# Performance work log

Measured on AMD Instinct MI355X. Metric: run time of the kernel, lower is better.

Reference implementation:

```python
import math
import jax, jax.numpy as jnp
from jax import lax

D_MODEL = 1024
BATCH = 16
SEQ = 256
DEPTH = 2
DEC_BATCH = 2
DEC_SEQ = 4096
PAST_LEN = 256

GRID_W = 64
HY_CH = D_MODEL // 2
FILT_BANDS = 16
FILT_EMB = 1 + 2 * FILT_BANDS
FILT_ORDER = 64
FAST_DECAY_PCT = 0.3
SLOW_DECAY_PCT = 1.5
DECAY_TARGET = 1e-2
MAX_DECAY = math.log(DECAY_TARGET) / FAST_DECAY_PCT
MIN_DECAY = math.log(DECAY_TARGET) / SLOW_DECAY_PCT
SHORT_CONV = 3
MLA_HEADS = 4
QK_NOPE = 128
QK_ROPE = 64
V_HEAD = 128
Q_LORA = D_MODEL // 4
KV_LORA = D_MODEL // 8
ROPE_THETA = 10000.0
Q_BLOCK = 128
FN_GROUPS = 8
FN_GROUP_CH = D_MODEL // FN_GROUPS
D_FF = 4 * D_MODEL
ALPHA = (2 * DEPTH) ** 0.25
BETA = (8 * DEPTH) ** -0.25
LN_EPS = 1e-5
RMS_EPS = 1e-6
W_IN0 = 3 * HY_CH + Q_LORA + KV_LORA + QK_ROPE
MIX_OUT0 = HY_CH + MLA_HEADS * V_HEAD


def layer_norm_plain(x):
    xf = x.astype(jnp.float32)
    mu = jnp.mean(xf, axis=-1, keepdims=True)
    var = jnp.mean(jnp.square(xf - mu), axis=-1, keepdims=True)
    return (xf - mu) * lax.rsqrt(var + LN_EPS)


def layer_norm(x, g, b):
    y = layer_norm_plain(x) * g.astype(jnp.float32) + b.astype(jnp.float32)
    return y.astype(x.dtype)


def rms_norm(x, g):
    xf = x.astype(jnp.float32)
    y = xf * lax.rsqrt(jnp.mean(jnp.square(xf), axis=-1, keepdims=True) + RMS_EPS)
    return (y * g.astype(jnp.float32)).astype(x.dtype)


def modulation(cond, w, b):
    m = jax.nn.silu(cond) @ w + b
    return jnp.split(m[:, None, :], 6, axis=-1)


def adaln(x, shift, scale):
    return (layer_norm_plain(x) * (1.0 + scale.astype(jnp.float32)) + shift.astype(jnp.float32)).astype(x.dtype)


def post_residual(x, out, gate, g, b):
    return layer_norm(ALPHA * x + gate * out, g, b)


def short_conv3(x, w, b):
    xp = jnp.pad(x, ((0, 0), (1, 1), (0, 0)))
    return xp[:, :-2] * w[0] + xp[:, 1:-1] * w[1] + xp[:, 2:] * w[2] + b


def hyena_filters(L, w1, b1, freq, w2, b2, w3):
    f32 = jnp.float32
    t = jnp.linspace(0.0, 1.0, L, dtype=f32)[:, None]
    w_ang = 2.0 * math.pi * jnp.arange(L, dtype=f32) / L
    bands = jnp.linspace(1e-4, FILT_BANDS - 1, FILT_BANDS, dtype=f32)
    ang = w_ang[:, None] * bands[None, :]
    z = jnp.concatenate([t, jnp.cos(ang), -jnp.sin(ang)], axis=-1)
    fr = freq.astype(f32)
    h = jnp.sin(fr * (z @ w1.astype(f32) + b1.astype(f32)))
    h = jnp.sin(fr * (h @ w2.astype(f32) + b2.astype(f32)))
    h = h @ w3.astype(f32)
    deltas = jnp.abs(jnp.linspace(MIN_DECAY, MAX_DECAY, HY_CH, dtype=f32))
    decay = jnp.exp(-t * deltas[None, :])
    h = h.reshape(L, 2, HY_CH) * decay[:, None, :]
    h = h / jnp.sum(jnp.abs(h), axis=(0, 1), keepdims=True)
    return h[:, 0], h[:, 1]


def long_conv_bidir(u, h_fwd, h_bwd, skip):
    L = u.shape[1]
    uf = u.astype(jnp.float32)
    k = jnp.concatenate([h_fwd, jnp.zeros((1, HY_CH), jnp.float32), h_bwd[1:][::-1]], axis=0)
    U = jnp.fft.rfft(uf, n=2 * L, axis=1)
    K = jnp.fft.rfft(k, n=2 * L, axis=0)
    y = jnp.fft.irfft(U * K[None], n=2 * L, axis=1)[:, :L]
    return y + uf * skip.astype(jnp.float32)


def hyena_mixer(p, conv_w, conv_b, hf_w1, hf_b1, hf_freq, hf_w2, hf_b2, hf_w3, hf_skip):
    L = p.shape[1]
    p = short_conv3(p, conv_w, conv_b)
    x0, x1, v = jnp.split(p, 3, axis=-1)
    h_fwd, h_bwd = hyena_filters(L, hf_w1, hf_b1, hf_freq, hf_w2, hf_b2, hf_w3)
    v = long_conv_bidir(v * x1, h_fwd, h_bwd, hf_skip).astype(p.dtype)
    return v * x0


def grid_rope_tables(L):
    rows = L // GRID_W
    f32 = jnp.float32
    row = jnp.repeat(jnp.arange(rows, dtype=f32), GRID_W)
    col = jnp.tile(jnp.arange(GRID_W, dtype=f32), rows)
    half = QK_ROPE // 2
    inv = 1.0 / (ROPE_THETA ** (jnp.arange(0, half, 2, dtype=f32) / half))
    ar = row[:, None] * inv[None, :]
    ac = col[:, None] * inv[None, :]
    ang = jnp.stack([ar, ar, ac, ac], axis=1).reshape(L, QK_ROPE)
    return jnp.cos(ang), jnp.sin(ang)


def apply_rope(x, cos, sin):
    xs = x.reshape(x.shape[:-1] + (2, 2, QK_ROPE // 4))
    x1, x2 = xs[..., 0, :], xs[..., 1, :]
    rot = jnp.stack([-x2, x1], axis=-2).reshape(x.shape)
    return (x * cos + rot * sin).astype(x.dtype)


def block_attention(q, k, v):
    b, lq, h, dk = q.shape
    nb = lq // Q_BLOCK
    scale = 1.0 / math.sqrt(dk)
    qb = q.reshape(b, nb, Q_BLOCK, h, dk).transpose(1, 0, 2, 3, 4)

    def attend(q_blk):
        s = jnp.einsum('bqhd,bkhd->bhqk', q_blk, k).astype(jnp.float32) * scale
        p = jax.nn.softmax(s, axis=-1)
        return jnp.einsum('bhqk,bkhd->bqhd', p.astype(v.dtype), v)

    ob = lax.map(attend, qb)
    return ob.transpose(1, 0, 2, 3, 4).reshape(b, lq, h, v.shape[-1])


def mla_query(q_c, q_norm, q_up):
    b, l, _ = q_c.shape
    q = (rms_norm(q_c, q_norm) @ q_up).reshape(b, l, MLA_HEADS, QK_NOPE + QK_ROPE)
    return q[..., :QK_NOPE], q[..., QK_NOPE:]


def mla_attend(q_nope, q_pe, kv_n, k_pe, kv_up):
    b, lk, _ = kv_n.shape
    kv = (kv_n @ kv_up).reshape(b, lk, MLA_HEADS, QK_NOPE + V_HEAD)
    k_nope, v = kv[..., :QK_NOPE], kv[..., QK_NOPE:]
    k_rope = jnp.broadcast_to(k_pe[:, :, None, :], (b, lk, MLA_HEADS, QK_ROPE)).astype(k_nope.dtype)
    k = jnp.concatenate([k_nope, k_rope], axis=-1)
    q = jnp.concatenate([q_nope, q_pe.astype(q_nope.dtype)], axis=-1)
    o = block_attention(q, k, v)
    return o.reshape(o.shape[0], o.shape[1], MLA_HEADS * V_HEAD)


def ab_front(x, mods, w_in, hyena_p):
    h = adaln(x, mods[0], mods[1])
    z = h @ w_in
    hy, q_c, kv_c, k_pe = jnp.split(z, [3 * HY_CH, 3 * HY_CH + Q_LORA, 3 * HY_CH + Q_LORA + KV_LORA], axis=-1)
    y_hy = hyena_mixer(hy, *hyena_p)
    return y_hy, q_c, kv_c, k_pe


def layer_ab_context(x, mods, w_in, hyena_p, mla_p, w_out, g, b):
    q_norm, q_up, kv_norm, kv_up = mla_p
    y_hy, q_c, kv_c, k_pe = ab_front(x, mods, w_in, hyena_p)
    q_nope, q_pe = mla_query(q_c, q_norm, q_up)
    kv_n = rms_norm(kv_c, kv_norm)
    y_mla = mla_attend(q_nope, q_pe, kv_n, k_pe, kv_up)
    out = jnp.concatenate([y_hy, y_mla.astype(y_hy.dtype)], axis=-1) @ w_out
    return post_residual(x, out, mods[2], g, b), kv_n, k_pe


def layer_ab_latent(x, mods, ctx_ckv, ctx_krope, w_in, hyena_p, mla_p, w_out, g, b):
    q_norm, q_up, kv_norm, kv_up = mla_p
    L = x.shape[1]
    y_hy, q_c, kv_c, k_pe = ab_front(x, mods, w_in, hyena_p)
    cos, sin = grid_rope_tables(L)
    q_nope, q_pe = mla_query(q_c, q_norm, q_up)
    q_pe = apply_rope(q_pe, cos[None, :, None, :], sin[None, :, None, :])
    k_pe = apply_rope(k_pe, cos[None], sin[None])
    kv_n = rms_norm(kv_c, kv_norm)
    kv_all = jnp.concatenate([kv_n, ctx_ckv.astype(kv_n.dtype)], axis=1)
    kpe_all = jnp.concatenate([k_pe, ctx_krope.astype(k_pe.dtype)], axis=1)
    y_mla = mla_attend(q_nope, q_pe, kv_all, kpe_all, kv_up)
    out = jnp.concatenate([y_hy, y_mla.astype(y_hy.dtype)], axis=-1) @ w_out
    return post_residual(x, out, mods[2], g, b)


def fourier_mix(h):
    b, l, d = h.shape
    hg = h.astype(jnp.float32).reshape(b, l, FN_GROUPS, FN_GROUP_CH)
    y = jnp.fft.fft2(hg, axes=(1, 3), norm='ortho').real
    return y.reshape(b, l, d).astype(h.dtype)


def layer_c(x, mods, w_out, g, b):
    h = adaln(x, mods[0], mods[1])
    out = fourier_mix(h) @ w_out
    return post_residual(x, out, mods[2], g, b)


def channel_mixer(x, mods, w1, w2, g, b):
    h = adaln(x, mods[3], mods[4])
    out = jnp.square(jax.nn.relu(h @ w1)) @ w2
    return post_residual(x, out, mods[5], g, b)


def setup_inputs(seed: int = 0) -> dict:
    key = jax.random.key(seed)
    ks = iter(jax.random.split(key, 48))
    f32 = jnp.float32

    def nrm(shape, scale):
        return jax.random.normal(next(ks), shape, f32) * scale

    def gain(n):
        return 1.0 + nrm((n,), 0.02)

    d = D_MODEL
    inp = {}
    inp['x_prompt'] = nrm((BATCH, SEQ, d), 1.0)
    inp['x_sample'] = nrm((DEC_BATCH, DEC_SEQ, d), 1.0)
    inp['cache_l0_ckv'] = nrm((DEC_BATCH, PAST_LEN, KV_LORA), 1.0)
    inp['cache_l0_krope'] = nrm((DEC_BATCH, PAST_LEN, QK_ROPE), 1.0)
    inp['c'] = nrm((DEC_BATCH, d), 1.0)
    inp['c_ctx'] = nrm((d,), 1.0)
    inp['l0_ada_w'] = nrm((d, 6 * d), d ** -0.5)
    inp['l0_ada_b'] = nrm((6 * d,), 0.02)
    inp['l0_w_in'] = nrm((d, W_IN0), d ** -0.5)
    inp['l0_conv_w'] = nrm((SHORT_CONV, 3 * HY_CH), SHORT_CONV ** -0.5)
    inp['l0_conv_b'] = nrm((3 * HY_CH,), 0.02)
    inp['l0_hf_w1'] = nrm((FILT_EMB, FILT_ORDER), FILT_EMB ** -0.5)
    inp['l0_hf_b1'] = nrm((FILT_ORDER,), 0.1)
    inp['l0_hf_freq'] = 1.0 + nrm((FILT_ORDER,), 0.1)
    inp['l0_hf_w2'] = nrm((FILT_ORDER, FILT_ORDER), FILT_ORDER ** -0.5)
    inp['l0_hf_b2'] = nrm((FILT_ORDER,), 0.1)
    inp['l0_hf_w3'] = nrm((FILT_ORDER, 2 * HY_CH), FILT_ORDER ** -0.5)
    inp['l0_hf_skip'] = nrm((HY_CH,), 0.5)
    inp['l0_q_norm'] = gain(Q_LORA)
    inp['l0_q_up'] = nrm((Q_LORA, MLA_HEADS * (QK_NOPE + QK_ROPE)), Q_LORA ** -0.5)
    inp['l0_kv_norm'] = gain(KV_LORA)
    inp['l0_kv_up'] = nrm((KV_LORA, MLA_HEADS * (QK_NOPE + V_HEAD)), KV_LORA ** -0.5)
    inp['l0_w_out'] = nrm((MIX_OUT0, d), BETA * MIX_OUT0 ** -0.5)
    inp['l0_ln1_g'] = gain(d)
    inp['l0_ln1_b'] = nrm((d,), 0.02)
    inp['l0_mlp_w1'] = nrm((d, D_FF), d ** -0.5)
    inp['l0_mlp_w2'] = nrm((D_FF, d), BETA * D_FF ** -0.5)
    inp['l0_ln2_g'] = gain(d)
    inp['l0_ln2_b'] = nrm((d,), 0.02)
    inp['l1_ada_w'] = nrm((d, 6 * d), d ** -0.5)
    inp['l1_ada_b'] = nrm((6 * d,), 0.02)
    inp['l1_w_out'] = nrm((d, d), BETA * d ** -0.5)
    inp['l1_ln1_g'] = gain(d)
    inp['l1_ln1_b'] = nrm((d,), 0.02)
    inp['l1_mlp_w1'] = nrm((d, D_FF), d ** -0.5)
    inp['l1_mlp_w2'] = nrm((D_FF, d), BETA * D_FF ** -0.5)
    inp['l1_ln2_g'] = gain(d)
    inp['l1_ln2_b'] = nrm((d,), 0.02)
    return inp


# ... rest of the reference not shown
```

## Files before the change

kernel.hip:

```cpp
#include <hip/hip_runtime.h>
#include <hip/hip_bf16.h>
#include <cstdio>
#include <cstdint>
#include <cmath>
namespace pg8 {
#define PG8_LAS __attribute__((address_space(3)))
typedef unsigned short bf16_t;
typedef short bf16x8 __attribute__((ext_vector_type(8)));
typedef float f32x4 __attribute__((ext_vector_type(4)));
typedef unsigned u32x4 __attribute__((ext_vector_type(4)));
constexpr int BM = 256, BK = 64, HALF = 128, HTB = HALF * BK * 2  , STAGE_BYTES = 8 * HTB, NXCD = 8, WGM = 8;

__host__ __device__ __forceinline__ int lds_byte(int r, int c) { const int st = (r >> 4) * 2 + (c >> 5), rr = r & 15, cc = c & 31, ob = rr * 64 + cc * 2; return st * 1024 + (ob ^ (((ob >> 9) & 1) << 5)); }
__host__ __device__ __forceinline__ void stage_rc(int b, int& R, int& C) { const int st = b / 1024, sb = b % 1024, swz = sb ^ (((sb >> 9) & 1) << 5); R = (st >> 1) * 16 + swz / 64; C = (st & 1) * 32 + (swz % 64) / 2; }
__host__ __device__ __forceinline__ int perm32(int rho) { const int n = rho >> 4, i = rho & 15; return 8 * (i >> 2) + 4 * n + (i & 3); }

struct Unit { int pm, pn; int k0, nt, mode, slab, need, tile; };
struct Gemm { const bf16_t* A; const bf16_t* Bt; int M, N, K; };

struct StaticOrder {
    int nM, nN, nwg, G, c;
    __host__ __device__ void init(int M, int N, int G_, int c_) { nM = M / BM; nN = N / BM; nwg = nM * nN; G = G_; c = c_; }
    __host__ __device__ bool next(int i, Unit& u) const {
        const long L = (long)i * G + c; if (L >= nwg) return false;
// ... 195 lines not shown
constexpr int MKV = MT + BS * PAST;
constexpr int LKS = LS + PAST;
constexpr int HY = 512, NH = 4, DQK = 192, DNOPE = 128, DROPE = 64, DVH = 128, QL = 256, KVL = 128;
constexpr int WINP = 2048;
constexpr float LN_EPS = 1e-5f, RMS_EPS = 1e-6f, ALPHA = 1.41421356237309515f;
constexpr int NPHASE = 17;

constexpr int att_shm_bytes = 2 * 16384 + 2 * 24576 + 2048 + 8 * 8 * 1024;
constexpr size_t MiB = 1u << 20, KiB = 1024;
constexpr size_t WS_CTL = 0, CTL_ZERO_BYTES = 1 * MiB;
constexpr size_t WS_MODS = 1 * MiB;
constexpr size_t WS_D256 = 1 * MiB + 256 * KiB;
constexpr size_t WS_H2 = 1 * MiB + 512 * KiB;
constexpr size_t WS_FPART_S = 3 * MiB;
constexpr size_t WS_FPART_P = 3 * MiB + 256 * KiB;
constexpr size_t WS_WIN_T = 4 * MiB, WS_QUP_T = 8 * MiB, WS_KVUP_T = 8 * MiB + 512 * KiB, WS_WOUT0_T = 9 * MiB;
constexpr size_t WS_W1_0 = 11 * MiB, WS_W2_0 = 19 * MiB, WS_W1_1 = 27 * MiB, WS_W2_1 = 35 * MiB, WS_WFOLD_T = 43 * MiB;
constexpr size_t WS_T = 48 * MiB;
constexpr size_t WS_FT_S = 48 * MiB, WS_FT_P = 64 * MiB, WS_UT_S = 65 * MiB, WS_UT_P = 73 * MiB;
constexpr size_t WS_W1T = 80 * MiB, WS_CBD = 82 * MiB;
constexpr size_t WS_D4096 = 96 * MiB;
constexpr size_t WS_KF_S = 96 * MiB, WS_KF_P = 109 * MiB, WS_V_S = 115 * MiB, WS_V_P = 124 * MiB;
constexpr size_t WS_H = 128 * MiB;
constexpr size_t WS_P = 152 * MiB, WS_ZS = 188 * MiB, WS_QN = 212 * MiB, WS_KVN = 218 * MiB, WS_Q = 225 * MiB, WS_X0 = 243 * MiB;
constexpr size_t WS_HID = 152 * MiB, WS_UV = 152 * MiB;
constexpr size_t WS_END = 256 * MiB;
constexpr int CW_TMO = 0, CW_Q = 64, CW_BAR = 4096, CW_ATT = 16384, CW_SPLIT = 32768;
constexpr size_t WS_APART = 152 * MiB; constexpr int APART_F = 8 * 4 * 16 * 64 + 8 * 128;

constexpr int RING_BYTES = 131072, LDSCTL_OFF = 160 * 1024 - 512, MISC_OFF = LDSCTL_OFF + 320, LDS_BYTES = 160 * 1024;
// ... 129 lines not shown
    template <bool SL> __device__ __forceinline__ void run(const f32x4 (&acc)[2][2][4][2], const Unit& u, int wr, int wc, int fr, int fq, const float* slab) const {
        const int m0 = u.pm * BM; bf16* kf; bf16* vv; int lk, key0, b;
        if (m0 < NP) { b = m0 / LP; key0 = 0; lk = LP; kf = KFp; vv = Vp; }
        else if (m0 < MT) { b = (m0 - NP) / LS; key0 = (m0 - NP) % LS; lk = LKS; kf = KFs; vv = Vs; }
        else { b = (m0 - MT) / PAST; key0 = LS + (m0 - MT) % PAST; lk = LKS; kf = KFs; vv = Vs; }
        const int h = u.pn;
        int rloc = wr * 64 + fr, c8 = wc * 32 + 8 * fq; asm volatile("" : "+v"(rloc), "+v"(c8));
#pragma unroll
        for (int ai = 0; ai < 2; ++ai)
#pragma unroll
            for (int m = 0; m < 4; ++m) { const int key = key0 + rloc + ai * HALF + m * 16; const size_t kr = (size_t)(b * NH + h) * lk + key;
                *(u32x4*)(kf + kr * DQK + c8) = pack8(acc[ai][0][m][0], acc[ai][0][m][1]);
                *(u32x4*)(vv + kr * DVH + c8) = pack8(acc[ai][1][m][0], acc[ai][1][m][1]); }
    }
};
template <int MF = 4> struct EpiRes {
    static constexpr bool PERM = false, AFTER_DRAIN = false;
    const float* xp; const float* xs; const float* gate;
    bf16* T;
    template <bool SL> __device__ __forceinline__ void run(const f32x4 (&acc)[2][2][4][2], const Unit& u, int wr, int wc, int fr, int fq, const float* slab) const {
        const int m0 = u.pm * (64 * MF), row0 = m0 + wr * (16 * MF) + fr, col0 = u.pn * BM + wc * 32 + 4 * fq;
        const float* g = gate + (size_t)req_of_row(m0) * 6144;
        f32x4 gv[2][2];
        if constexpr (MF == 4) {
#pragma unroll
            for (int bj = 0; bj < 2; ++bj)
#pragma unroll
                for (int n = 0; n < 2; ++n) gv[bj][n] = *(const f32x4*)(g + col0 + bj * HALF + n * 16); }
#pragma unroll
        for (int ai = 0; ai < 2; ++ai)
#pragma unroll
            for (int m = 0; m < MF; ++m) { const int row = row0 + ai * (32 * MF) + m * 16;
                const float* xr = (row < NP) ? xp + (size_t)row * DM : xs + (size_t)(row - NP) * DM;
                const float* gr = gate + (size_t)req_of_row(row) * 6144;
#pragma unroll
                for (int bj = 0; bj < 2; ++bj)
#pragma unroll
                    for (int n = 0; n < 2; ++n) { const int col = col0 + bj * HALF + n * 16; const f32x4 xv = *(const f32x4*)(xr + col); f32x4 a = acc[ai][bj][m][n]; SLAB_ADD(a, ai, bj, m, n);
                        const f32x4 gg = (MF == 4) ? gv[bj][n] : *(const f32x4*)(gr + col);
                        const f32x4 t = xv * ALPHA + gg * a; v2u w; w.x = cvt_pk_bf16(t[0], t[1]); w.y = cvt_pk_bf16(t[2], t[3]); *(v2u*)(T + (size_t)row * DM + col) = w; } }
    }
};
struct EpiUp {
    static constexpr bool PERM = true, AFTER_DRAIN = false;
    bf16* H;
    template <bool SL> __device__ __forceinline__ void run(const f32x4 (&acc)[2][2][4][2], const Unit& u, int wr, int wc, int fr, int fq, const float* slab) const {
        const int row0 = u.pm * BM + wr * 64 + fr, colt = u.pn * BM + wc * 32 + 8 * fq;
#pragma unroll
        for (int ai = 0; ai < 2; ++ai)
#pragma unroll
            for (int m = 0; m < 4; ++m) { const int row = row0 + ai * HALF + m * 16;
#pragma unroll
                for (int bj = 0; bj < 2; ++bj) { f32x4 a = acc[ai][bj][m][0], b = acc[ai][bj][m][1];
#pragma unroll
                    for (int e = 0; e < 4; ++e) { const float x = fmaxf(a[e], 0.f), y = fmaxf(b[e], 0.f); a[e] = x * x; b[e] = y * y; }
// ... 256 lines not shown
__device__ __forceinline__ void load_row(const bf16* p, int lane, f32x4 (&v)[4]) {
#pragma unroll
    for (int j = 0; j < 4; ++j) { const v2u w = ((const v2u*)p)[lane + 64 * j]; v[j] = (f32x4){bf2f((unsigned short)(w.x & 0xffffu)), bf2f((unsigned short)(w.x >> 16)), bf2f((unsigned short)(w.y & 0xffffu)), bf2f((unsigned short)(w.y >> 16))}; }
}
__device__ __forceinline__ void load_row(const float* p, int lane, f32x4 (&v)[4]) {
#pragma unroll
    for (int j = 0; j < 4; ++j) v[j] = ((const f32x4*)p)[lane + 64 * j];
}
__device__ __forceinline__ void adaln_store(const f32x4 (&v)[4], const float* shift, const float* scale, bf16* hrow, int lane) {
    float mean, rstd; row_stats(v, mean, rstd);
#pragma unroll
    for (int j = 0; j < 4; ++j) { const int c = 4 * lane + 256 * j; const f32x4 sc = *(const f32x4*)(scale + c), sh = *(const f32x4*)(shift + c);
        const f32x4 h = (v[j] - mean) * rstd * (sc + 1.0f) + sh;
        v2u w; w.x = pk2(h[0], h[1]); w.y = pk2(h[2], h[3]); *(v2u*)(hrow + c) = w; }
}
__device__ __forceinline__ void ln_affine(f32x4 (&v)[4], const float* g, const float* b, int lane) {
    float mean, rstd; row_stats(v, mean, rstd);
#pragma unroll
    for (int j = 0; j < 4; ++j) { const int c = 4 * lane + 256 * j; v[j] = (v[j] - mean) * rstd * *(const f32x4*)(g + c) + *(const f32x4*)(b + c); }
}
__device__ __forceinline__ void store_row(float* p, int lane, const f32x4 (&v)[4]) {
#pragma unroll
    for (int j = 0; j < 4; ++j) ((f32x4*)p)[lane + 64 * j] = v[j];
}

namespace hconv {
using bf16x8 = __attribute__((ext_vector_type(8))) short;
using f32x16 = __attribute__((ext_vector_type(16))) float;
constexpr int UB = 8256;
constexpr int SLOT = 16384 + 2 * UB;
__device__ __forceinline__ int crow(int r, int hi) { return (r & 3) + 8 * (r >> 2) + 4 * hi; }
__device__ __forceinline__ void item(const bf16* __restrict__ GRB, const bf16* __restrict__ UT, const float* __restrict__ FP, const float* __restrict__ skipv, const bf16* __restrict__ X0, bf16* __restrict__ YM,
// ... 76 lines not shown
            LAS bf16* yl = (LAS bf16*)(lds + slot * SLOT);
#pragma unroll
            for (int Q = 0; Q < 8; ++Q)
#pragma unroll
                for (int g = 0; g < 16; ++g) { const int t = 16 * (32 * Q + crow(g, h)) + c; yl[b * LS + t] = (bf16)f2bf(acc[Q][g] * inv_norm); }
        }
    }
    __syncthreads();
#pragma unroll
    for (int i = 0; i < 16; ++i) { const int q = tid + 512 * i; const size_t row = (size_t)NP + q; const v2u xv = x0v[i];
        const float y0 = bf2f(*(const LAS bf16*)(lds + 0 * SLOT + 2 * q)), y1 = bf2f(*(const LAS bf16*)(lds + 1 * SLOT + 2 * q)), y2 = bf2f(*(const LAS bf16*)(lds + 2 * SLOT + 2 * q)), y3 = bf2f(*(const LAS bf16*)(lds + 3 * SLOT + 2 * q));
        v2u o; o.x = pk2(y0 * bf2f((unsigned short)(xv.x & 0xffffu)), y1 * bf2f((unsigned short)(xv.x >> 16))); o.y = pk2(y2 * bf2f((unsigned short)(xv.y & 0xffffu)), y3 * bf2f((unsigned short)(xv.y >> 16)));
        *(v2u*)(YM + row * DM + ch0) = o; }
    __syncthreads();
}
static_assert(4 * SLOT <= LDSCTL_OFF, "four channel slots fit in LDS");
}

__global__ void __launch_bounds__(512, 2) fwd_kernel(Args args) {
    extern __shared__ __attribute__((aligned(16))) unsigned char lds_raw[];
    LAS unsigned char* lds = (LAS unsigned char*)lds_raw;
    volatile LAS unsigned* MISC = (volatile LAS unsigned*)(lds + MISC_OFF);
    const int wave = __builtin_amdgcn_readfirstlane((int)threadIdx.x >> 6);
    const int G = gridDim.x; const int bx = blockIdx.x; const int vcu = (G % 8 == 0) ? (bx % 8) * (G / 8) + bx / 8 : bx;
    const int gw = vcu * 8 + wave, NGW = G * 8, NGT = G * 512;
#define FRESH() const int lane = fresh_lane(); const int tid = wave * 64 + lane; const int gt = vcu * 512 + tid; (void)gt
    unsigned char* ws = args.ws;
    gu32* ctl = (gu32*)(ws + WS_CTL);
    float* MODS = (float*)(ws + WS_MODS);
    float* X = args.out;
    bf16* T = (bf16*)(ws + WS_T);
    bf16* HB = (bf16*)(ws + WS_H);
    for (int u = threadIdx.x; u < (LDS_BYTES - LDSCTL_OFF) / 4; u += 512) ((LAS unsigned*)(lds + LDSCTL_OFF))[u] = 0u;
    __syncthreads();
    XcdBarrier bar; bar.bar = (unsigned*)(ctl + CW_BAR) + args.li * XCD_BAR_WORDS; bar.x = 0; bar.st = nullptr;
    if (!MK_PER_PHASE) bar = xcd_barrier_post((unsigned*)(ctl + CW_BAR) + args.li * XCD_BAR_WORDS, MISC + 8);
    const int lo = args.ph_lo, hi = args.ph_hi;
#ifndef NO_CONV
#define NO_CONV 0
#endif
#ifndef NO_ATT
#define NO_ATT 0
#endif
#ifndef PHASE_MASK
#define PHASE_MASK 0x1FFFF
// ... 234 lines not shown
          pg8::gemm_phase<EpiStore, pg8::StaticOrder, PG8_ALIGN, PG8_SP2>(lds, g, S, E, tid); }
        { int bx2 = (bx + 144) % G; asm volatile("" : "+s"(bx2)); const int lane2 = fresh_lane(); const int tid = wave * 64 + lane2;
          pg8::Gemm g{(const bf16*)(ws + WS_KVN), (const bf16*)(ws + WS_KVUP_T), MKV, 1024, k256}; pg8::StaticOrder S; S.init(MKV, 1024, G, bx2);
          EpiKV E{(bf16*)(ws + WS_KF_S), (bf16*)(ws + WS_KF_P), (bf16*)(ws + WS_V_S), (bf16*)(ws + WS_V_P)};
          pg8::gemm_phase<EpiKV, pg8::StaticOrder, PG8_ALIGN, PG8_SP2>(lds, g, S, E, tid); }
        { int bx3 = (bx + 88) % G; asm volatile("" : "+s"(bx3)); const int lane3 = fresh_lane(); const int tid = wave * 64 + lane3;
          pg8::Gemm g{(const bf16*)(ws + WS_W1T), (const bf16*)(ws + WS_CBD), DM, 2048, DM}; pg8::StaticOrder S; S.init(DM, 2048, G, bx3);
          EpiStore E{(bf16*)(ws + WS_WFOLD_T), 2048};
          pg8::gemm_phase<EpiStore, pg8::StaticOrder, PG8_ALIGN, PG8_SP2>(lds, g, S, E, tid); }
    }
    SEAM(4);

    if (IN(5)) {
        FRESH();
        asm volatile("; ==== PHASE 5 ====");
        constexpr int NA_S = 2 * BS * NH * (LS / 256), NC_S = HY / 4, NA_P = BP * NH, NC_P = HY / 2, NW_T = (WI_ALL - WI_L0) / 8, NITEM = NA_S + NC_S + NA_P + NC_P + NW_T;
        bf16* YM = HB;
        for (;;) {
            if (tid == 0) MISC[0] = __hip_atomic_fetch_add((unsigned*)(ctl + CW_Q + 64 * args.li), 1u, RLX_AGENT);
            __syncthreads();
            const int it = __builtin_amdgcn_readfirstlane((int)MISC[0]);
            __syncthreads();
            if (it >= NITEM) break;
            { const int cls = it < NA_S ? 0 : it < NA_S + NC_S ? 1 : it < NA_S + NC_S + NA_P ? 2 : it < NA_S + NC_S + NA_P + NC_P ? 3 : 4; if (!((args.mask >> cls) & 1)) continue; }
            const int lane = fresh_lane(); const int tid = wave * 64 + lane;
            const bool isA_S = it < NA_S, isA_P = (it >= NA_S + NC_S) && (it < NA_S + NC_S + NA_P);
            if (isA_S || isA_P) { if (!NO_ATT) {
                int b, h, row0, lk, pos0, koff = 0, nkeys; const bf16 *kf, *vv; float* part = nullptr; unsigned* cnt = nullptr;
                if (isA_S) { const int un = it >> 1, half = it & 1; b = un / (NH * 16); h = (un / 16) % NH; const int qb = un % 16; row0 = NP + b * LS + qb * 256; lk = LKS; pos0 = qb * 256; kf = (const bf16*)(ws + WS_KF_S); vv = (const bf16*)(ws + WS_V_S);
                    nkeys = LKS / 2; koff = half * (LKS / 2); part = (float*)(ws + WS_APART) + (size_t)un * APART_F; cnt = (unsigned*)(ctl + CW_ATT + args.li * 8192 + un * 64); }
                else { const int u = it - NA_S - NC_S; b = u / NH; h = u % NH; row0 = b * LP; lk = LP; pos0 = -1; kf = (const bf16*)(ws + WS_KF_P); vv = (const bf16*)(ws + WS_V_P); nkeys = LP; }
                att::attn_dense_body((const bf16*)(ws + WS_Q) + (size_t)row0 * 768 + h * DQK, kf + ((size_t)(b * NH + h) * lk + koff) * DQK, vv + ((size_t)(b * NH + h) * lk + koff) * DVH,
                                     YM + (size_t)row0 * DM + HY + h * DVH, nkeys, pos0, (LAS char*)lds, tid, part, cnt, MISC); }
            } else if (it < NA_S + NC_S) {
                hconv::item((const bf16*)(ws + WS_FT_S), (const bf16*)(ws + WS_UT_S), (const float*)(ws + WS_FPART_S), args.in[I_HFSKIP], (const bf16*)(ws + WS_X0), YM, (it - NA_S) * 4, lds, tid, lane, wave);
            } else if (it >= NA_S + NC_S + NA_P + NC_P) {
                LAS float* scr = (LAS float*)(lds + wave * 16384);
                weight_item(args, ws, scr, WI_L0 + (it - (NA_S + NC_S + NA_P + NC_P)) * 8 + wave, lane);
                __syncthreads();
            } else if (!NO_CONV) {
                const int ch0 = (it - NA_S - NC_S - NA_P) * 2;
                const float* FT = (const float*)(ws + WS_FT_P); const float* FP = (const float*)(ws + WS_FPART_P);
                const bf16* UT = (const bf16*)(ws + WS_UT_P);
                LAS float* Gs = (LAS float*)lds;
                LAS float* Us = (LAS float*)(lds + 8192);
                for (int q = tid; q < 2 * 512; q += 512) { const int cl = q >> 9, e = q & 511; if (e < 2 * LP - 1) { const int d = e - (LP - 1); const int ch = ch0 + cl;
                    Gs[cl * 576 + e + (e >> 4)] = d >= 0 ? FT[(size_t)ch * LP + d] : FT[(size_t)(512 + ch) * LP - d]; } }
                for (int q = tid; q < 2 * BP * LP / 8; q += 512) { const int cl = q >> 9, b = (q >> 5) & 15, l8 = (q & 31) * 8; const v4u v = *(const v4u*)(UT + ((size_t)b * 512 + ch0 + cl) * LP + l8);
                    LAS float* d = Us + (cl * BP + b) * LP + l8; d[0] = bf2f((unsigned short)(v.x & 0xffffu)); d[1] = bf2f((unsigned short)(v.x >> 16)); d[2] = bf2f((unsigned short)(v.y & 0xffffu)); d[3] = bf2f((unsigned short)(v.y >> 16));
                    d[4] = bf2f((unsigned short)(v.z & 0xffffu)); d[5] = bf2f((unsigned short)(v.z >> 16)); d[6] = bf2f((unsigned short)(v.w & 0xffffu)); d[7] = bf2f((unsigned short)(v.w >> 16)); }
                const int cl = tid >> 8, ch = ch0 + cl, b = (tid >> 4) & 15, t0 = (tid & 15) * 16;
                const float nsum = ((FP[ch * 4] + FP[ch * 4 + 1]) + (FP[ch * 4 + 2] + FP[ch * 4 + 3])) + ((FP[(512 + ch) * 4] + FP[(512 + ch) * 4 + 1]) + (FP[(512 + ch) * 4 + 2] + FP[(512 + ch) * 4 + 3]));
                const float inv_norm = 1.f / nsum, skip = args.in[I_HFSKIP][ch];
                const bf16* X0 = (const bf16*)(ws + WS_X0);
                float x0v[16];
#pragma unroll
                for (int i = 0; i < 16; ++i) x0v[i] = bf2f(X0[((size_t)b * LP + t0 + i) * 512 + ch]);
                __syncthreads();
                {
                    float y[16];
#pragma unroll
                    for (int i = 0; i < 16; ++i) y[i] = 0.f;
                    const LAS float* ub = Us + (cl * BP + b) * LP; const LAS float* gs = Gs + cl * 576;
                    for (int s0 = 0; s0 < LP; s0 += 16) {
                        const int base0 = t0 + LP - 1 - s0;
                        float W[31];
#pragma unroll
                        for (int j = 0; j < 31; ++j) { const int e = base0 - 15 + j; W[j] = gs[e + (e >> 4)]; }
#pragma unroll
                        for (int k = 0; k < 16; ++k) { const float uu = ub[s0 + k];
#pragma unroll
                            for (int i = 0; i < 16; ++i) y[i] += W[15 - k + i] * uu; }
                    }
#pragma unroll
                    for (int i = 0; i < 16; ++i) { const size_t row = (size_t)b * LP + t0 + i;
                        const float v = y[i] * inv_norm + skip * ub[t0 + i];
                        YM[row * DM + ch] = (bf16)f2bf(v * x0v[i]); }
                }
                __syncthreads();
            }
        }
    }
    SEAM(5);

    if (IN(6)) {
        FRESH();
        asm volatile("; ==== PHASE 6 ====");
        pg8::Gemm g{HB, (const bf16*)(ws + WS_WOUT0_T), MT, DM, DM}; pg8::StaticOrder S; S.init((MT / 192) * 256, DM, G, bx);
        EpiRes<3> E{args.in[I_XP], args.in[I_XS], MODS + 2 * 1024, T};
        pg8::gemm_phase<EpiRes<3>, pg8::StaticOrder, PG8_ALIGN, PG8_SP2, 3>(lds, g, S, E, tid);
    }
    SEAM(6);

    if (IN(7)) {
        FRESH();
        asm volatile("; ==== PHASE 7 ====");
        for (int m = gw; m < MT; m += NGW) {
            const float* md = MODS + (size_t)req_of_row(m) * 6144;
            f32x4 v[4]; load_row(T + (size_t)m * DM, lane, v); ln_affine(v, args.in[I_LN1G0], args.in[I_LN1B0], lane); store_row(X + (size_t)m * DM, lane, v);
            adaln_store(v, md + 3 * 1024, md + 4 * 1024, HB + (size_t)m * DM, lane);
        }
    }
    SEAM(7);

    if (IN(8)) {
        FRESH();
        asm volatile("; ==== PHASE 8 ====");
        pg8::Gemm g{HB, (const bf16*)(ws + WS_W1_0), MT, FF, DM}; pg8::StaticOrder S; S.init(MT, FF, G, bx);
        EpiUp E{(bf16*)(ws + WS_HID)};
        pg8::gemm_phase<EpiUp, pg8::StaticOrder, PG8_ALIGN, PG8_SP2>(lds, g, S, E, tid);
    }
    SEAM(8);

    if (IN(9)) {
        FRESH();
        asm volatile("; ==== PHASE 9 ====");
        pg8::Gemm g{(const bf16*)(ws + WS_HID), (const bf16*)(ws + WS_W2_0), MT, DM, FF}; pg8::StaticOrder S; S.init((MT / 192) * 256, DM, G, bx);
        EpiRes<3> E{X, X + (size_t)NP * DM, MODS + 5 * 1024, T};
        pg8::gemm_phase<EpiRes<3>, pg8::StaticOrder, PG8_ALIGN, PG8_SP2, 3>(lds, g, S, E, tid);
    }
    SEAM(9);

    if (IN(10)) {
        FRESH();
        asm volatile("; ==== PHASE 10 ====");
        const float* MODS1 = MODS + 3 * 6144;
        for (int it = bx; it < MT / 32; it += G) {
            const int m0 = it * 32; const bool smp = m0 >= NP; const int L = smp ? LS : LP; const int l0 = smp ? (m0 - NP) % LS : m0 % LP; const int seq = smp ? (m0 - NP) / LS : m0 / LP;
            LAS bf16* ht = (LAS bf16*)lds;
            const float* md = MODS1 + (size_t)req_of_row(m0) * 6144;
            for (int rr = 0; rr < 4; ++rr) { const int i = wave * 4 + rr, m = m0 + i;
                f32x4 v[4]; load_row(T + (size_t)m * DM, lane, v); ln_affine(v, args.in[I_LN2G0], args.in[I_LN2B0], lane); store_row(X + (size_t)m * DM, lane, v);
                float mean, rstd; row_stats(v, mean, rstd);
#pragma unroll
                for (int j = 0; j < 4; ++j) { const int c = 4 * lane + 256 * j; const f32x4 sc = *(const f32x4*)(md + 1024 + c), sh = *(const f32x4*)(md + c);
                    const f32x4 h = (v[j] - mean) * rstd * (sc + 1.0f) + sh;
#pragma unroll
                    for (int e = 0; e < 4; ++e) ht[(c + e) * 40 + i] = (bf16)f2bf(h[e]); }
            }
            __syncthreads();
            bf16* HT = HB + (smp ? (size_t)NP * DM + (size_t)seq * DM * LS : (size_t)seq * DM * LP) + l0;
            for (int q = tid; q < 1024 * 4; q += 512) { const int c = q >> 2, part = q & 3; const v4u v = *(const LAS v4u*)(ht + c * 40 + part * 8); *(v4u*)(HT + (size_t)c * L + part * 8) = v; }
            __syncthreads();
        }
        for (size_t i = gt; i < (size_t)LS * LS / 8; i += NGT) {
            const int rho = (int)(i >> 9), l8 = (int)(i & 511) * 8; const int k = rho > 2048 ? rho - 2048 : rho; unsigned w[4];
#pragma unroll
// ... 10 lines not shown
        asm volatile("; ==== PHASE 11 ====");
        { pg8::Gemm g{(const bf16*)(ws + WS_D4096), HB + (size_t)NP * DM, LS, BS * DM, LS}; pg8::SplitOrder S; S.init(LS, BS * DM, LS, G, vcu, SLABS(200), SPLIT_CNT(3));
          EpiDft E{(bf16*)(ws + WS_UV), LS, NP};
          pg8::gemm_phase<EpiDft, pg8::SplitOrder, PG8_ALIGN, PG8_SP2>(lds, g, S, E, tid); }
        { int bx2 = (bx + 128) % G; asm volatile("" : "+s"(bx2)); const int lane2 = fresh_lane(); const int tid = wave * 64 + lane2;
          pg8::Gemm g{(const bf16*)(ws + WS_D256), HB, LP, BP * DM, LP}; pg8::StaticOrder S; S.init(LP, BP * DM, G, bx2);
          EpiDft E{(bf16*)(ws + WS_UV), LP, 0};
          pg8::gemm_phase<EpiDft, pg8::StaticOrder, PG8_ALIGN, PG8_SP2>(lds, g, S, E, tid); }
    }
    SEAM(11);

    if (IN(12)) {
        FRESH();
        asm volatile("; ==== PHASE 12 ====");
        pg8::Gemm g{(const bf16*)(ws + WS_UV), (const bf16*)(ws + WS_WFOLD_T), MT, DM, 2048}; pg8::StaticOrder S; S.init((MT / 192) * 256, DM, G, bx);
        EpiRes<3> E{X, X + (size_t)NP * DM, MODS + 3 * 6144 + 2 * 1024, T};
        pg8::gemm_phase<EpiRes<3>, pg8::StaticOrder, PG8_ALIGN, PG8_SP2, 3>(lds, g, S, E, tid);
    }
    SEAM(12);

    if (IN(13)) {
        FRESH();
        asm volatile("; ==== PHASE 13 ====");
        for (int m = gw; m < MT; m += NGW) {
            const float* md = MODS + 3 * 6144 + (size_t)req_of_row(m) * 6144;
            f32x4 v[4]; load_row(T + (size_t)m * DM, lane, v); ln_affine(v, args.in[I_LN1G1], args.in[I_LN1B1], lane); store_row(X + (size_t)m * DM, lane, v);
            adaln_store(v, md + 3 * 1024, md + 4 * 1024, HB + (size_t)m * DM, lane);
        }
    }
    SEAM(13);

    if (IN(14)) {
        FRESH();
        asm volatile("; ==== PHASE 14 ====");
        pg8::Gemm g{HB, (const bf16*)(ws + WS_W1_1), MT, FF, DM}; pg8::StaticOrder S; S.init(MT, FF, G, bx);
        EpiUp E{(bf16*)(ws + WS_HID)};
        pg8::gemm_phase<EpiUp, pg8::StaticOrder, PG8_ALIGN, PG8_SP2>(lds, g, S, E, tid);
    }
    SEAM(14);

    if (IN(15)) {
        FRESH();
        asm volatile("; ==== PHASE 15 ====");
        pg8::Gemm g{(const bf16*)(ws + WS_HID), (const bf16*)(ws + WS_W2_1), MT, DM, FF}; pg8::StaticOrder S; S.init((MT / 192) * 256, DM, G, bx);
        EpiRes<3> E{X, X + (size_t)NP * DM, MODS + 3 * 6144 + 5 * 1024, T};
        pg8::gemm_phase<EpiRes<3>, pg8::StaticOrder, PG8_ALIGN, PG8_SP2, 3>(lds, g, S, E, tid);
    }
    SEAM(15);

    if (IN(16)) {
        FRESH();
        asm volatile("; ==== PHASE 16 ====");
        for (int m = gw; m < MT; m += NGW) {
            f32x4 v[4]; load_row(T + (size_t)m * DM, lane, v); ln_affine(v, args.in[I_LN2G1], args.in[I_LN2B1], lane); store_row(X + (size_t)m * DM, lane, v);
        }
    }
#undef IN
#undef SEAM
}

extern "C" void kernel_launch(void* const* d_in, const int* in_sizes, int n_in, void* d_out, int out_size, void* d_ws, size_t ws_size, hipStream_t stream) {
// ... 32 lines not shown
```

Before: 1.146 ms.

## Recompute LayerNorm residual from bf16 T with saved stats; MFMA prompt Hyena conv

```diff
diff --git a/kernel.hip b/kernel.hip
--- a/kernel.hip
+++ b/kernel.hip
@@ -233,6 +233,7 @@
 constexpr size_t WS_H2 = 1 * MiB + 512 * KiB;
 constexpr size_t WS_FPART_S = 3 * MiB;
 constexpr size_t WS_FPART_P = 3 * MiB + 256 * KiB;
+constexpr size_t WS_STATS = 3 * MiB + 512 * KiB;
 constexpr size_t WS_WIN_T = 4 * MiB, WS_QUP_T = 8 * MiB, WS_KVUP_T = 8 * MiB + 512 * KiB, WS_WOUT0_T = 9 * MiB;
 constexpr size_t WS_W1_0 = 11 * MiB, WS_W2_0 = 19 * MiB, WS_W1_1 = 27 * MiB, WS_W2_1 = 35 * MiB, WS_WFOLD_T = 43 * MiB;
 constexpr size_t WS_T = 48 * MiB;
@@ -392,31 +393,29 @@
                 *(u32x4*)(vv + kr * DVH + c8) = pack8(acc[ai][1][m][0], acc[ai][1][m][1]); }
     }
 };
-template <int MF = 4> struct EpiRes {
+template <int MF = 4, bool FROM_T = false> struct EpiRes {
     static constexpr bool PERM = false, AFTER_DRAIN = false;
     const float* xp; const float* xs; const float* gate;
-    bf16* T;
+    bf16* T; const float* stats; const float* lng; const float* lnb;
     template <bool SL> __device__ __forceinline__ void run(const f32x4 (&acc)[2][2][4][2], const Unit& u, int wr, int wc, int fr, int fq, const float* slab) const {
         const int m0 = u.pm * (64 * MF), row0 = m0 + wr * (16 * MF) + fr, col0 = u.pn * BM + wc * 32 + 4 * fq;
-        const float* g = gate + (size_t)req_of_row(m0) * 6144;
-        f32x4 gv[2][2];
-        if constexpr (MF == 4) {
-#pragma unroll
-            for (int bj = 0; bj < 2; ++bj)
-#pragma unroll
-                for (int n = 0; n < 2; ++n) gv[bj][n] = *(const f32x4*)(g + col0 + bj * HALF + n * 16); }
-#pragma unroll
-        for (int ai = 0; ai < 2; ++ai)
-#pragma unroll
-            for (int m = 0; m < MF; ++m) { const int row = row0 + ai * (32 * MF) + m * 16;
-                const float* xr = (row < NP) ? xp + (size_t)row * DM : xs + (size_t)(row - NP) * DM;
-                const float* gr = gate + (size_t)req_of_row(row) * 6144;
-#pragma unroll
-                for (int bj = 0; bj < 2; ++bj)
-#pragma unroll
-                    for (int n = 0; n < 2; ++n) { const int col = col0 + bj * HALF + n * 16; const f32x4 xv = *(const f32x4*)(xr + col); f32x4 a = acc[ai][bj][m][n]; SLAB_ADD(a, ai, bj, m, n);
-                        const f32x4 gg = (MF == 4) ? gv[bj][n] : *(const f32x4*)(gr + col);
-                        const f32x4 t = xv * ALPHA + gg * a; v2u w; w.x = cvt_pk_bf16(t[0], t[1]); w.y = cvt_pk_bf16(t[2], t[3]); *(v2u*)(T + (size_t)row * DM + col) = w; } }
+#pragma unroll
+        for (int bj = 0; bj < 2; ++bj)
+#pragma unroll
+            for (int n = 0; n < 2; ++n) { const int col = col0 + bj * HALF + n * 16;
+                f32x4 g4, b4; if constexpr (FROM_T) { g4 = *(const f32x4*)(lng + col); b4 = *(const f32x4*)(lnb + col); }
+#pragma unroll
+                for (int ai = 0; ai < 2; ++ai)
+#pragma unroll
+                    for (int m = 0; m < MF; ++m) { const int row = row0 + ai * (32 * MF) + m * 16;
+                        const f32x4 gg = *(const f32x4*)(gate + (size_t)req_of_row(row) * 6144 + col);
+                        f32x4 xv;
+                        if constexpr (FROM_T) { const v2u w = *(const v2u*)(T + (size_t)row * DM + col); const float mean = stats[2 * row], rstd = stats[2 * row + 1];
+                            const f32x4 t = {bf2f((unsigned short)(w.x & 0xffffu)), bf2f((unsigned short)(w.x >> 16)), bf2f((unsigned short)(w.y & 0xffffu)), bf2f((unsigned short)(w.y >> 16))};
+                            xv = (t - mean) * rstd * g4 + b4; }
+                        else { const float* xr = (row < NP) ? xp + (size_t)row * DM : xs + (size_t)(row - NP) * DM; xv = *(const f32x4*)(xr + col); }
+                        f32x4 a = acc[ai][bj][m][n]; SLAB_ADD(a, ai, bj, m, n);
+                        const f32x4 t2 = xv * ALPHA + gg * a; v2u o; o.x = cvt_pk_bf16(t2[0], t2[1]); o.y = cvt_pk_bf16(t2[2], t2[3]); *(v2u*)(T + (size_t)row * DM + col) = o; } }
     }
 };
 struct EpiUp {
@@ -703,8 +702,9 @@
         const f32x4 h = (v[j] - mean) * rstd * (sc + 1.0f) + sh;
         v2u w; w.x = pk2(h[0], h[1]); w.y = pk2(h[2], h[3]); *(v2u*)(hrow + c) = w; }
 }
-__device__ __forceinline__ void ln_affine(f32x4 (&v)[4], const float* g, const float* b, int lane) {
+__device__ __forceinline__ void ln_affine(f32x4 (&v)[4], const float* g, const float* b, int lane, float* st = nullptr) {
     float mean, rstd; row_stats(v, mean, rstd);
+    if (st && lane == 0) { st[0] = mean; st[1] = rstd; }
 #pragma unroll
     for (int j = 0; j < 4; ++j) { const int c = 4 * lane + 256 * j; v[j] = (v[j] - mean) * rstd * *(const f32x4*)(g + c) + *(const f32x4*)(b + c); }
 }
@@ -811,6 +811,57 @@
         *(v2u*)(YM + row * DM + ch0) = o; }
     __syncthreads();
 }
+constexpr int PUB = 576, PSLOT = 1024 + 16 * PUB;
+__device__ __forceinline__ void prompt_item(const float* __restrict__ FT, const bf16* __restrict__ UT, const float* __restrict__ FP, const float* __restrict__ skipv, const bf16* __restrict__ X0, bf16* __restrict__ YM,
+                                            int ch0, LAS unsigned char* lds, const int tid, const int lane, const int wave) {
+    const int ch = ch0 + wave; LAS unsigned char* slot = lds + wave * PSLOT;
+    {
+        LAS bf16* gr = (LAS bf16*)slot;
+#pragma unroll
+        for (int i = 0; i < 8; ++i) { const int e = lane + 64 * i; const int d = LP - e; float v = 0.f; if (e != 0) v = d >= 0 ? FT[(size_t)ch * LP + d] : FT[(size_t)(HY + ch) * LP - d]; gr[e] = (bf16)f2bf(v); }
+#pragma unroll
+        for (int i = 0; i < 8; ++i) { const int q = lane + 64 * i, b = q >> 5, j = q & 31; const v4u v = ((const v4u*)(UT + ((size_t)b * HY + ch) * LP))[j]; *(LAS v4u*)(slot + 1024 + b * PUB + 32 + 16 * j) = v; }
+        { const int b = lane >> 2, j = lane & 3; const v4u z = {0u, 0u, 0u, 0u}; *(LAS v4u*)(slot + 1024 + b * PUB + (j < 2 ? 16 * j : 32 + 512 + 16 * (j - 2))) = z; }
+    }
+    asm volatile("s_waitcnt vmcnt(0) lgkmcnt(0)" ::: "memory");
+    const int r = lane & 31, h = lane >> 5, c = r & 15, bh = r >> 4, c0 = c & 1, c1 = c >> 1; const unsigned sh = 16u * (unsigned)c0;
+    const float nsum = ((FP[ch * 4] + FP[ch * 4 + 1]) + (FP[ch * 4 + 2] + FP[ch * 4 + 3])) + ((FP[(HY + ch) * 4] + FP[(HY + ch) * 4 + 1]) + (FP[(HY + ch) * 4 + 2] + FP[(HY + ch) * 4 + 3]));
+    const float inv_norm = 1.f / nsum, skn = skipv[ch] * nsum;
+    const LAS unsigned char* ubuf = slot + 1024;
+    f32x16 acc[8];
+#pragma unroll
+    for (int ct = 0; ct < 8; ++ct) { const LAS bf16* ul = (const LAS bf16*)(ubuf + (2 * ct + bh) * PUB + 32);
+#pragma unroll
+        for (int g = 0; g < 16; ++g) acc[ct][g] = g < 8 ? skn * bf2f(ul[16 * crow(g, h) + c]) : 0.f; }
+    const LAS unsigned char* ap = slot + 2 * (240 - 16 * (r < 15 ? r : 15) + 8 * h);
+    const LAS unsigned char* bp = ubuf + bh * PUB + 16 * h + 4 * c1;
+    int nks = 17; asm volatile("" : "+s"(nks));
+    for (int ks = 0; ks < nks; ++ks) {
+        const bf16x8 af = *(const LAS bf16x8*)(ap + 32 * ks);
+#pragma unroll
+        for (int ct = 0; ct < 8; ++ct) { const LAS unsigned* bq = (const LAS unsigned*)(bp + 2 * ct * PUB + 32 * ks);
+            const unsigned d0 = bq[0], d1 = bq[1], d2 = bq[2], d3 = bq[3], d4 = bq[4];
+            u32x4 bw; bw.x = __builtin_amdgcn_alignbit(d1, d0, sh); bw.y = __builtin_amdgcn_alignbit(d2, d1, sh); bw.z = __builtin_amdgcn_alignbit(d3, d2, sh); bw.w = __builtin_amdgcn_alignbit(d4, d3, sh);
+            acc[ct] = __builtin_amdgcn_mfma_f32_32x32x16_bf16(af, __builtin_bit_cast(bf16x8, bw), acc[ct], 0, 0, 0); }
+    }
+    asm volatile("s_waitcnt lgkmcnt(0)" ::: "memory");
+    {
+        LAS bf16* yl = (LAS bf16*)(slot + 1024);
+#pragma unroll
+        for (int ct = 0; ct < 8; ++ct)
+#pragma unroll
+            for (int g = 0; g < 8; ++g) yl[(2 * ct + bh) * LP + 16 * crow(g, h) + c] = (bf16)f2bf(acc[ct][g] * inv_norm);
+    }
+    __syncthreads();
+#pragma unroll
+    for (int i = 0; i < 8; ++i) { const int q = tid + 512 * i;
+        const v4u xv = *(const v4u*)(X0 + (size_t)q * HY + ch0); unsigned xw[4] = {xv.x, xv.y, xv.z, xv.w}, ow[4];
+#pragma unroll
+        for (int k = 0; k < 4; ++k) { const float ya = bf2f(*(const LAS bf16*)(lds + (2 * k) * PSLOT + 1024 + 2 * q)), yb = bf2f(*(const LAS bf16*)(lds + (2 * k + 1) * PSLOT + 1024 + 2 * q));
+            ow[k] = pk2(ya * bf2f((unsigned short)(xw[k] & 0xffffu)), yb * bf2f((unsigned short)(xw[k] >> 16))); }
+        *(v4u*)(YM + (size_t)q * DM + ch0) = (v4u){ow[0], ow[1], ow[2], ow[3]}; }
+    __syncthreads();
+}
 static_assert(4 * SLOT <= LDSCTL_OFF, "four channel slots fit in LDS");
 }
 
@@ -826,6 +877,7 @@
     gu32* ctl = (gu32*)(ws + WS_CTL);
     float* MODS = (float*)(ws + WS_MODS);
     float* X = args.out;
+    float* STATS = (float*)(ws + WS_STATS);
     bf16* T = (bf16*)(ws + WS_T);
     bf16* HB = (bf16*)(ws + WS_H);
     for (int u = threadIdx.x; u < (LDS_BYTES - LDSCTL_OFF) / 4; u += 512) ((LAS unsigned*)(lds + LDSCTL_OFF))[u] = 0u;
@@ -1090,7 +1142,7 @@
     if (IN(5)) {
         FRESH();
         asm volatile("; ==== PHASE 5 ====");
-        constexpr int NA_S = 2 * BS * NH * (LS / 256), NC_S = HY / 4, NA_P = BP * NH, NC_P = HY / 2, NW_T = (WI_ALL - WI_L0) / 8, NITEM = NA_S + NC_S + NA_P + NC_P + NW_T;
+        constexpr int NA_S = 2 * BS * NH * (LS / 256), NC_S = HY / 4, NA_P = BP * NH, NC_P = HY / 8, NW_T = (WI_ALL - WI_L0) / 8, NITEM = NA_S + NC_S + NA_P + NC_P + NW_T;
         bf16* YM = HB;
         for (;;) {
             if (tid == 0) MISC[0] = __hip_atomic_fetch_add((unsigned*)(ctl + CW_Q + 64 * args.li), 1u, RLX_AGENT);
@@ -1115,45 +1167,7 @@
                 weight_item(args, ws, scr, WI_L0 + (it - (NA_S + NC_S + NA_P + NC_P)) * 8 + wave, lane);
                 __syncthreads();
             } else if (!NO_CONV) {
-                const int ch0 = (it - NA_S - NC_S - NA_P) * 2;
-                const float* FT = (const float*)(ws + WS_FT_P); const float* FP = (const float*)(ws + WS_FPART_P);
-                const bf16* UT = (const bf16*)(ws + WS_UT_P);
-                LAS float* Gs = (LAS float*)lds;
-                LAS float* Us = (LAS float*)(lds + 8192);
-                for (int q = tid; q < 2 * 512; q += 512) { const int cl = q >> 9, e = q & 511; if (e < 2 * LP - 1) { const int d = e - (LP - 1); const int ch = ch0 + cl;
-                    Gs[cl * 576 + e + (e >> 4)] = d >= 0 ? FT[(size_t)ch * LP + d] : FT[(size_t)(512 + ch) * LP - d]; } }
-                for (int q = tid; q < 2 * BP * LP / 8; q += 512) { const int cl = q >> 9, b = (q >> 5) & 15, l8 = (q & 31) * 8; const v4u v = *(const v4u*)(UT + ((size_t)b * 512 + ch0 + cl) * LP + l8);
-                    LAS float* d = Us + (cl * BP + b) * LP + l8; d[0] = bf2f((unsigned short)(v.x & 0xffffu)); d[1] = bf2f((unsigned short)(v.x >> 16)); d[2] = bf2f((unsigned short)(v.y & 0xffffu)); d[3] = bf2f((unsigned short)(v.y >> 16));
-                    d[4] = bf2f((unsigned short)(v.z & 0xffffu)); d[5] = bf2f((unsigned short)(v.z >> 16)); d[6] = bf2f((unsigned short)(v.w & 0xffffu)); d[7] = bf2f((unsigned short)(v.w >> 16)); }
-                const int cl = tid >> 8, ch = ch0 + cl, b = (tid >> 4) & 15, t0 = (tid & 15) * 16;
-                const float nsum = ((FP[ch * 4] + FP[ch * 4 + 1]) + (FP[ch * 4 + 2] + FP[ch * 4 + 3])) + ((FP[(512 + ch) * 4] + FP[(512 + ch) * 4 + 1]) + (FP[(512 + ch) * 4 + 2] + FP[(512 + ch) * 4 + 3]));
-                const float inv_norm = 1.f / nsum, skip = args.in[I_HFSKIP][ch];
-                const bf16* X0 = (const bf16*)(ws + WS_X0);
-                float x0v[16];
-#pragma unroll
-                for (int i = 0; i < 16; ++i) x0v[i] = bf2f(X0[((size_t)b * LP + t0 + i) * 512 + ch]);
-                __syncthreads();
-                {
-                    float y[16];
-#pragma unroll
-                    for (int i = 0; i < 16; ++i) y[i] = 0.f;
-                    const LAS float* ub = Us + (cl * BP + b) * LP; const LAS float* gs = Gs + cl * 576;
-                    for (int s0 = 0; s0 < LP; s0 += 16) {
-                        const int base0 = t0 + LP - 1 - s0;
-                        float W[31];
-#pragma unroll
-                        for (int j = 0; j < 31; ++j) { const int e = base0 - 15 + j; W[j] = gs[e + (e >> 4)]; }
-#pragma unroll
-                        for (int k = 0; k < 16; ++k) { const float uu = ub[s0 + k];
-#pragma unroll
-                            for (int i = 0; i < 16; ++i) y[i] += W[15 - k + i] * uu; }
-                    }
-#pragma unroll
-                    for (int i = 0; i < 16; ++i) { const size_t row = (size_t)b * LP + t0 + i;
-                        const float v = y[i] * inv_norm + skip * ub[t0 + i];
-                        YM[row * DM + ch] = (bf16)f2bf(v * x0v[i]); }
-                }
-                __syncthreads();
+                hconv::prompt_item((const float*)(ws + WS_FT_P), (const bf16*)(ws + WS_UT_P), (const float*)(ws + WS_FPART_P), args.in[I_HFSKIP], (const bf16*)(ws + WS_X0), YM, (it - NA_S - NC_S - NA_P) * 8, lds, tid, lane, wave);
             }
         }
     }
@@ -1163,8 +1177,8 @@
         FRESH();
         asm volatile("; ==== PHASE 6 ====");
         pg8::Gemm g{HB, (const bf16*)(ws + WS_WOUT0_T), MT, DM, DM}; pg8::StaticOrder S; S.init((MT / 192) * 256, DM, G, bx);
-        EpiRes<3> E{args.in[I_XP], args.in[I_XS], MODS + 2 * 1024, T};
-        pg8::gemm_phase<EpiRes<3>, pg8::StaticOrder, PG8_ALIGN, PG8_SP2, 3>(lds, g, S, E, tid);
+        EpiRes<3, false> E{args.in[I_XP], args.in[I_XS], MODS + 2 * 1024, T, nullptr, nullptr, nullptr};
+        pg8::gemm_phase<EpiRes<3, false>, pg8::StaticOrder, PG8_ALIGN, PG8_SP2, 3>(lds, g, S, E, tid);
     }
     SEAM(6);
 
@@ -1173,7 +1187,7 @@
         asm volatile("; ==== PHASE 7 ====");
         for (int m = gw; m < MT; m += NGW) {
             const float* md = MODS + (size_t)req_of_row(m) * 6144;
-            f32x4 v[4]; load_row(T + (size_t)m * DM, lane, v); ln_affine(v, args.in[I_LN1G0], args.in[I_LN1B0], lane); store_row(X + (size_t)m * DM, lane, v);
+            f32x4 v[4]; load_row(T + (size_t)m * DM, lane, v); ln_affine(v, args.in[I_LN1G0], args.in[I_LN1B0], lane, STATS + 2 * m);
             adaln_store(v, md + 3 * 1024, md + 4 * 1024, HB + (size_t)m * DM, lane);
         }
     }
@@ -1192,8 +1206,8 @@
         FRESH();
         asm volatile("; ==== PHASE 9 ====");
         pg8::Gemm g{(const bf16*)(ws + WS_HID), (const bf16*)(ws + WS_W2_0), MT, DM, FF}; pg8::StaticOrder S; S.init((MT / 192) * 256, DM, G, bx);
-        EpiRes<3> E{X, X + (size_t)NP * DM, MODS + 5 * 1024, T};
-        pg8::gemm_phase<EpiRes<3>, pg8::StaticOrder, PG8_ALIGN, PG8_SP2, 3>(lds, g, S, E, tid);
+        EpiRes<3, true> E{nullptr, nullptr, MODS + 5 * 1024, T, STATS, args.in[I_LN1G0], args.in[I_LN1B0]};
+        pg8::gemm_phase<EpiRes<3, true>, pg8::StaticOrder, PG8_ALIGN, PG8_SP2, 3>(lds, g, S, E, tid);
     }
     SEAM(9);
 
@@ -1206,7 +1220,7 @@
             LAS bf16* ht = (LAS bf16*)lds;
             const float* md = MODS1 + (size_t)req_of_row(m0) * 6144;
             for (int rr = 0; rr < 4; ++rr) { const int i = wave * 4 + rr, m = m0 + i;
-                f32x4 v[4]; load_row(T + (size_t)m * DM, lane, v); ln_affine(v, args.in[I_LN2G0], args.in[I_LN2B0], lane); store_row(X + (size_t)m * DM, lane, v);
+                f32x4 v[4]; load_row(T + (size_t)m * DM, lane, v); ln_affine(v, args.in[I_LN2G0], args.in[I_LN2B0], lane, STATS + 2 * m);
                 float mean, rstd; row_stats(v, mean, rstd);
 #pragma unroll
                 for (int j = 0; j < 4; ++j) { const int c = 4 * lane + 256 * j; const f32x4 sc = *(const f32x4*)(md + 1024 + c), sh = *(const f32x4*)(md + c);
@@ -1247,8 +1261,8 @@
         FRESH();
         asm volatile("; ==== PHASE 12 ====");
         pg8::Gemm g{(const bf16*)(ws + WS_UV), (const bf16*)(ws + WS_WFOLD_T), MT, DM, 2048}; pg8::StaticOrder S; S.init((MT / 192) * 256, DM, G, bx);
-        EpiRes<3> E{X, X + (size_t)NP * DM, MODS + 3 * 6144 + 2 * 1024, T};
-        pg8::gemm_phase<EpiRes<3>, pg8::StaticOrder, PG8_ALIGN, PG8_SP2, 3>(lds, g, S, E, tid);
+        EpiRes<3, true> E{nullptr, nullptr, MODS + 3 * 6144 + 2 * 1024, T, STATS, args.in[I_LN2G0], args.in[I_LN2B0]};
+        pg8::gemm_phase<EpiRes<3, true>, pg8::StaticOrder, PG8_ALIGN, PG8_SP2, 3>(lds, g, S, E, tid);
     }
     SEAM(12);
 
@@ -1257,7 +1271,7 @@
         asm volatile("; ==== PHASE 13 ====");
         for (int m = gw; m < MT; m += NGW) {
             const float* md = MODS + 3 * 6144 + (size_t)req_of_row(m) * 6144;
-            f32x4 v[4]; load_row(T + (size_t)m * DM, lane, v); ln_affine(v, args.in[I_LN1G1], args.in[I_LN1B1], lane); store_row(X + (size_t)m * DM, lane, v);
+            f32x4 v[4]; load_row(T + (size_t)m * DM, lane, v); ln_affine(v, args.in[I_LN1G1], args.in[I_LN1B1], lane, STATS + 2 * m);
             adaln_store(v, md + 3 * 1024, md + 4 * 1024, HB + (size_t)m * DM, lane);
         }
     }
@@ -1276,8 +1290,8 @@
         FRESH();
         asm volatile("; ==== PHASE 15 ====");
         pg8::Gemm g{(const bf16*)(ws + WS_HID), (const bf16*)(ws + WS_W2_1), MT, DM, FF}; pg8::StaticOrder S; S.init((MT / 192) * 256, DM, G, bx);
-        EpiRes<3> E{X, X + (size_t)NP * DM, MODS + 3 * 6144 + 5 * 1024, T};
-        pg8::gemm_phase<EpiRes<3>, pg8::StaticOrder, PG8_ALIGN, PG8_SP2, 3>(lds, g, S, E, tid);
+        EpiRes<3, true> E{nullptr, nullptr, MODS + 3 * 6144 + 5 * 1024, T, STATS, args.in[I_LN1G1], args.in[I_LN1B1]};
+        pg8::gemm_phase<EpiRes<3, true>, pg8::StaticOrder, PG8_ALIGN, PG8_SP2, 3>(lds, g, S, E, tid);
     }
     SEAM(15);
 
```

Result: faster. 1.120 ms (-2.3%).
